# Performance work log

Measured on AMD Instinct MI355X. Metric: run time of the kernel, lower is better.

Reference implementation:

```python
"""One inference step (DEPTH layers) of a conditioned hybrid decoder trunk with two parallel token mixers and a squared-ReLU MLP, post-LayerNorm with DeepNorm residual scaling and adaLN (shift/scale/gate) conditioning.

Per layer, with residual stream x and per-sequence conditioning c:
  (sh1,sc1,g1,sh2,sc2,g2) = c @ w_ada + b_ada
  u   = x * (1 + sc1) + sh1
  [z_pool | x_conv | B | C | gate_pool | gate_conv] = u @ w_in   (one combined input projection)
  pool branch : causal multi-scale trailing-window mean (windows 2,4,8,16 on 4 channel groups, cumulative-sum form) minus token,
                per-group linear map, per-channel scale, projection to D_MODEL
  conv branch : B * dwconv3(C * x_conv) (causal depthwise width-3), projection to D_MODEL
  mix = (sigmoid(gate_pool) * pool + sigmoid(gate_conv) * conv) @ w_o
  x   = LN1(alpha * x + g1 * mix)
  x   = LN2(alpha * x + g2 * MLP(x * (1 + sc2) + sh2)),  MLP = relu(. W1 + b1)^2 W2 + b2

Inputs:
  x_prompt (BATCH, SEQ, D_MODEL), x_sample (DEC_BATCH, DEC_SEQ, D_MODEL)
  state_pool (DEPTH, DEC_BATCH, POOL_HIST, POOL_WIDTH): last 15 pooling-branch input rows per sample sequence
  state_conv (DEPTH, DEC_BATCH, CONV_HIST, CONV_WIDTH): last 2 gated conv input rows (C * x_conv) per sample sequence
  c_prompt (BATCH, D_MODEL), c_sample (DEC_BATCH, D_MODEL), then weights stacked over DEPTH.
Output tuple:
  y_prompt          (BATCH, SEQ, D_MODEL)
  y_sample          (DEC_BATCH, DEC_SEQ, D_MODEL)
  new_pool_prompt   (DEPTH, BATCH, POOL_HIST, POOL_WIDTH)
  new_conv_prompt   (DEPTH, BATCH, CONV_HIST, CONV_WIDTH)
  new_pool_sample   (DEPTH, DEC_BATCH, POOL_HIST, POOL_WIDTH)
  new_conv_sample   (DEPTH, DEC_BATCH, CONV_HIST, CONV_WIDTH)
"""
import jax, jax.numpy as jnp
from jax import lax

D_MODEL = 2048
BATCH = 4
SEQ = 2048
DEPTH = 1
DEC_BATCH = 128
DEC_SEQ = 1
PAST_LEN = 16384

POOL_WIDTH = D_MODEL // 2
POOL_WINDOWS = (2, 4, 8, 16)
N_POOL_GROUPS = len(POOL_WINDOWS)
POOL_GROUP = POOL_WIDTH // N_POOL_GROUPS
POOL_HIST = max(POOL_WINDOWS) - 1
CONV_WIDTH = D_MODEL // 2
CONV_K = 3
CONV_HIST = CONV_K - 1
D_FF = 4 * D_MODEL
IN_WIDTH = POOL_WIDTH + 3 * CONV_WIDTH + 2 * D_MODEL
N_ADA = 6
ALPHA = (2 * DEPTH) ** 0.25
BETA = (8 * DEPTH) ** -0.25
LN_EPS = 1e-5


def _layernorm(x, g, b):
    xf = x.astype(jnp.float32)
    mu = jnp.mean(xf, axis=-1, keepdims=True)
    var = jnp.mean(jnp.square(xf - mu), axis=-1, keepdims=True)
    y = (xf - mu) * lax.rsqrt(var + LN_EPS)
    return (y * g.astype(jnp.float32) + b.astype(jnp.float32)).astype(x.dtype)


def _pool_mixer(z, hist, pos, grp_w, scale):
    L = z.shape[1]
    zz = jnp.concatenate([hist.astype(z.dtype), z], axis=1)
    zf = zz.astype(jnp.float32)
    cs = jnp.concatenate([jnp.zeros_like(zf[:, :1]), jnp.cumsum(zf, axis=1)], axis=1)
    upper = cs[:, POOL_HIST + 1:]
    means = []
    for g, w in enumerate(POOL_WINDOWS):
        sl = slice(g * POOL_GROUP, (g + 1) * POOL_GROUP)
        lower = cs[:, POOL_HIST + 1 - w: POOL_HIST + 1 - w + L, sl]
        cnt = jnp.minimum(w, pos + 1).astype(jnp.float32)
        means.append((upper[..., sl] - lower) / cnt[None, :, None])
    pooled = (jnp.concatenate(means, axis=-1) - z.astype(jnp.float32)).astype(z.dtype)
    B = z.shape[0]
    pg = pooled.reshape(B, L, N_POOL_GROUPS, POOL_GROUP)
    out = jnp.einsum('blgi,gio->blgo', pg, grp_w).reshape(B, L, POOL_WIDTH) * scale
    return out, zz[:, -POOL_HIST:]


def _short_conv(v, hist, conv_w):
    L = v.shape[1]
    vv = jnp.concatenate([hist.astype(v.dtype), v], axis=1)
    out = conv_w[0] * vv[:, 0:L]
    for k in range(1, CONV_K):
        out = out + conv_w[k] * vv[:, k:k + L]
    return out, vv[:, -CONV_HIST:]


def _layer(x, c, pool_hist, conv_hist, pos, w_ada, b_ada, w_in, pool_grp_w, pool_scale, conv_w,
           w_pool_up, w_conv_up, w_o, ln1_g, ln1_b, w_ff1, b_ff1, w_ff2, b_ff2, ln2_g, ln2_b):
    ada = (c @ w_ada + b_ada)[:, None, :]
    sh1, sc1, g1, sh2, sc2, g2 = jnp.split(ada, N_ADA, axis=-1)
    u = x * (1 + sc1) + sh1
    proj = u @ w_in
    o1 = POOL_WIDTH
    o2 = o1 + CONV_WIDTH
    o3 = o2 + CONV_WIDTH
    o4 = o3 + CONV_WIDTH
    o5 = o4 + D_MODEL
    z_p, x_c, b_c, c_c, gate_p, gate_c = jnp.split(proj, [o1, o2, o3, o4, o5], axis=-1)
    y_p, new_pool = _pool_mixer(z_p, pool_hist, pos, pool_grp_w, pool_scale)
    y_p = y_p @ w_pool_up
    y_c, new_conv = _short_conv(c_c * x_c, conv_hist, conv_w)
    y_c = (b_c * y_c) @ w_conv_up
    mixed = (jax.nn.sigmoid(gate_p) * y_p + jax.nn.sigmoid(gate_c) * y_c) @ w_o
    x = _layernorm(ALPHA * x + g1 * mixed, ln1_g, ln1_b)
    u2 = x * (1 + sc2) + sh2
    h = jnp.square(jax.nn.relu(u2 @ w_ff1 + b_ff1))
    x = _layernorm(ALPHA * x + g2 * (h @ w_ff2 + b_ff2), ln2_g, ln2_b)
    return x, new_pool, new_conv


def setup_inputs(seed: int = 0) -> dict:
    key = jax.random.key(seed)
    ks = jax.random.split(key, 32)
    f32 = jnp.float32

    def nrm(k, shape, s):
        return jax.random.normal(k, shape, f32) * s

    d = {}
    d["x_prompt"] = nrm(ks[0], (BATCH, SEQ, D_MODEL), 1.0)
    d["x_sample"] = nrm(ks[1], (DEC_BATCH, DEC_SEQ, D_MODEL), 1.0)
    d["state_pool"] = nrm(ks[2], (DEPTH, DEC_BATCH, POOL_HIST, POOL_WIDTH), 1.0)
    d["state_conv"] = nrm(ks[3], (DEPTH, DEC_BATCH, CONV_HIST, CONV_WIDTH), 1.0)
    d["c_prompt"] = nrm(ks[4], (BATCH, D_MODEL), 1.0)
    d["c_sample"] = nrm(ks[5], (DEC_BATCH, D_MODEL), 1.0)
    d["w_ada"] = nrm(ks[6], (DEPTH, D_MODEL, N_ADA * D_MODEL), 0.3 * D_MODEL ** -0.5)
    d["b_ada"] = nrm(ks[7], (DEPTH, N_ADA * D_MODEL), 0.02)
    d["w_in"] = nrm(ks[8], (DEPTH, D_MODEL, IN_WIDTH), D_MODEL ** -0.5)
    d["pool_grp_w"] = nrm(ks[9], (DEPTH, N_POOL_GROUPS, POOL_GROUP, POOL_GROUP), POOL_GROUP ** -0.5)
    d["pool_scale"] = 1.0 + nrm(ks[10], (DEPTH, POOL_WIDTH), 0.1)
    d["conv_w"] = nrm(ks[11], (DEPTH, CONV_K, CONV_WIDTH), CONV_K ** -0.5)
    d["w_pool_up"] = nrm(ks[12], (DEPTH, POOL_WIDTH, D_MODEL), POOL_WIDTH ** -0.5)
    d["w_conv_up"] = nrm(ks[13], (DEPTH, CONV_WIDTH, D_MODEL), CONV_WIDTH ** -0.5)
    d["w_o"] = nrm(ks[14], (DEPTH, D_MODEL, D_MODEL), BETA * D_MODEL ** -0.5)
    d["ln1_g"] = 1.0 + nrm(ks[15], (DEPTH, D_MODEL), 0.05)
    d["ln1_b"] = nrm(ks[16], (DEPTH, D_MODEL), 0.02)
    d["w_ff1"] = nrm(ks[17], (DEPTH, D_MODEL, D_FF), D_MODEL ** -0.5)
    d["b_ff1"] = nrm(ks[18], (DEPTH, D_FF), 0.02)
    d["w_ff2"] = nrm(ks[19], (DEPTH, D_FF, D_MODEL), BETA * D_FF ** -0.5)
    d["b_ff2"] = nrm(ks[20], (DEPTH, D_MODEL), 0.02)
    d["ln2_g"] = 1.0 + nrm(ks[21], (DEPTH, D_MODEL), 0.05)
    d["ln2_b"] = nrm(ks[22], (DEPTH, D_MODEL), 0.02)
    return d


def reference(x_prompt, x_sample, state_pool, state_conv, c_prompt, c_sample,
              w_ada, b_ada, w_in, pool_grp_w, pool_scale, conv_w, w_pool_up, w_conv_up, w_o,
              ln1_g, ln1_b, w_ff1, b_ff1, w_ff2, b_ff2, ln2_g, ln2_b):
    pos_prompt = jnp.arange(SEQ, dtype=jnp.int32)
    pos_sample = PAST_LEN + jnp.arange(x_sample.shape[1], dtype=jnp.int32)
    nb = x_prompt.shape[0]
    zero_pool = jnp.zeros((nb, POOL_HIST, POOL_WIDTH), x_prompt.dtype)
    zero_conv = jnp.zeros((nb, CONV_HIST, CONV_WIDTH), x_prompt.dtype)
    xp, xs = x_prompt, x_sample
    pool_p, conv_p, pool_s, conv_s = [], [], [], []
    for l in range(DEPTH):
        lw = (w_ada[l], b_ada[l], w_in[l], pool_grp_w[l], pool_scale[l], conv_w[l],
              w_pool_up[l], w_conv_up[l], w_o[l], ln1_g[l], ln1_b[l],
              w_ff1[l], b_ff1[l], w_ff2[l], b_ff2[l], ln2_g[l], ln2_b[l])
        xp, npp, ncp = _layer(xp, c_prompt, zero_pool, zero_conv, pos_prompt, *lw)
        xs, nps, ncs = _layer(xs, c_sample, state_pool[l], state_conv[l], pos_sample, *lw)
        pool_p.append(npp)
        conv_p.append(ncp)
        pool_s.append(nps)
        conv_s.append(ncs)
    return (xp, xs, jnp.stack(pool_p), jnp.stack(conv_p), jnp.stack(pool_s), jnp.stack(conv_s))
```

## Files before the change

### kernel.hip

```cpp
#include <hip/hip_runtime.h>
#include <cstdio>
#include <cstdint>

#define LAS __attribute__((address_space(3)))
typedef unsigned short bf16_t;
typedef short bf16x8 __attribute__((ext_vector_type(8)));
typedef float f32x4 __attribute__((ext_vector_type(4)));
typedef float f32x2 __attribute__((ext_vector_type(2)));
typedef unsigned u32x4 __attribute__((ext_vector_type(4)));
typedef unsigned u32x2 __attribute__((ext_vector_type(2)));

constexpr int D = 2048, NB = 4, SEQ = 2048, NS = 128;
constexpr int MP = NB * SEQ;
constexpr int MV = MP + NS;
constexpr int MPAD = 8448;
constexpr int PW = 1024, CW = 1024, DFF = 8192, INW = 8192, NADA = 6 * D, NCOND = NB + NS;
constexpr float ALPHA = 1.18920711500272f;
constexpr float LN_EPS = 1e-5f;
constexpr int NADAP = 256 * 64;
__device__ __forceinline__ int adac(int n) { return n + 16 * (n / 48); }

constexpr size_t MiB = 1u << 20;
constexpr size_t WS_CTL = 0;
constexpr size_t WS_ADA = 352 * MiB;
// ... 318 lines not shown
#pragma unroll
    for (int r = 0; r < 8; ++r) { const int idx = tid + r * 512, row = idx >> 6, c4 = idx & 63;
        *(LAS f32x4*)(As + row * AP + c4 * 4) = *(const f32x4*)(a.pool_grp_w + ((size_t)(g * 256 + i0 + row)) * 256 + c4 * 4); }
    const int lane = tid & 63, wave = tid >> 6, fr = lane & 15, kq = lane >> 4, mt = wave >> 1, np = (wave & 1) * 2;
    f32x4 acc[2] = {(f32x4){0.f, 0.f, 0.f, 0.f}, (f32x4){0.f, 0.f, 0.f, 0.f}};
#pragma unroll 1
    for (int h = 0; h < 2; ++h) {
        __syncthreads();
#pragma unroll
        for (int r = 0; r < 4; ++r) { const int idx = tid + r * 512, o = idx >> 4, c4 = idx & 15;
            const float sc = a.pool_scale[g * 256 + h * 128 + o];
            *(LAS f32x4*)(Bs + o * BP + c4 * 4) = *(const f32x4*)(a.w_pool_up + (size_t)(g * 256 + h * 128 + o) * D + n0 + c4 * 4) * sc; }
        __syncthreads();
#pragma unroll 8
        for (int o4 = 0; o4 < 32; ++o4) {
            const float av = As[(mt * 16 + fr) * AP + h * 128 + o4 * 4 + kq];
            const float b0 = Bs[(o4 * 4 + kq) * BP + np * 16 + fr], b1 = Bs[(o4 * 4 + kq) * BP + np * 16 + 16 + fr];
            acc[0] = __builtin_amdgcn_mfma_f32_16x16x4f32(av, b0, acc[0], 0, 0, 0);
            acc[1] = __builtin_amdgcn_mfma_f32_16x16x4f32(av, b1, acc[1], 0, 0, 0);
        }
    }
#pragma unroll
    for (int t = 0; t < 2; ++t)
        *(u32x2*)(WT + (size_t)(n0 + (np + t) * 16 + fr) * PW + g * 256 + i0 + mt * 16 + kq * 4) = (u32x2){pk2(acc[t][0], acc[t][1]), pk2(acc[t][2], acc[t][3])};
    __syncthreads();
}

__device__ __forceinline__ void p1_modulate(const Args& a, const float* ada, bf16_t* U, int gw, int NGW, int lane) {
    if (NGW >= 2 * 8 * NS && (gw & 1) == 0 && (gw >> 1) < 8 * NS) {
        const int r = MP + (gw >> 4), c = ((gw >> 1) & 7) * 256 + 4 * lane;
        const float* ar = ada + (size_t)cond_row(r) * NADAP;
        const f32x4 v = *(const f32x4*)(a.x_sample + (size_t)(r - MP) * D + c) * (*(const f32x4*)(ar + adac(D + c)) + 1.f) + *(const f32x4*)(ar + adac(c));
        *(u32x2*)(U + (size_t)r * D + c) = (u32x2){pk2(v[0], v[1]), pk2(v[2], v[3])};
    }
    for (int r = gw; r < (NGW >= 2 * 8 * NS ? MP : MV); r += NGW) {
        u32x2* o8 = (u32x2*)(U + (size_t)r * D) + lane;
        const f32x4* xr = (const f32x4*)x_rowp(a.x_prompt, a.x_sample, r) + lane;
        const float* ar = ada + (size_t)cond_row(r) * NADAP;
#pragma unroll
        for (int j = 0; j < 8; ++j) { const int c = 4 * (lane + 64 * j); const f32x4 v = __builtin_nontemporal_load(xr + 64 * j) * (*(const f32x4*)(ar + adac(D + c)) + 1.f) + *(const f32x4*)(ar + adac(c));
            o8[64 * j] = (u32x2){pk2(v[0], v[1]), pk2(v[2], v[3])}; }
    }
}

__device__ __forceinline__ void p3_mixer(const Args& a, const bf16_t* proj, bf16_t* PRE, bf16_t* CIN, int tid) {
    const int j0 = 2 * tid, wave = tid >> 6, W = 2 << (wave >> 1);
    const f32x2 cw0 = *(const f32x2*)(a.conv_w + j0), cw1 = *(const f32x2*)(a.conv_w + CW + j0), cw2 = *(const f32x2*)(a.conv_w + 2 * CW + j0);
    float* const npp = a.out + O_NPP; float* const ncp = a.out + O_NCP; float* const nps = a.out + O_NPS; float* const ncs = a.out + O_NCS;
    for (int it = blockIdx.x; it < 384; it += gridDim.x) {
        if (it < 256) {
            const int b = it >> 6, s0 = (it & 63) * 32;
            const bf16_t* pb = proj + (size_t)(b * SEQ) * INW + j0;
            float S0 = 0.f, S1 = 0.f;
            for (int i = 1; i < W; ++i) { const int s = s0 - i; if (s >= 0) { const unsigned w = *(const unsigned*)(pb + (size_t)s * INW); S0 += bflo(w); S1 += bfhi(w); } }
            float v1a = 0.f, v1b = 0.f, v2a = 0.f, v2b = 0.f;
            if (s0 >= 1) { const bf16_t* p = pb + (size_t)(s0 - 1) * INW; const unsigned wx = *(const unsigned*)(p + 1024), wc = *(const unsigned*)(p + 3072); v1a = bflo(wc) * bflo(wx); v1b = bfhi(wc) * bfhi(wx); }
            if (s0 >= 2) { const bf16_t* p = pb + (size_t)(s0 - 2) * INW; const unsigned wx = *(const unsigned*)(p + 1024), wc = *(const unsigned*)(p + 3072); v2a = bflo(wc) * bflo(wx); v2b = bfhi(wc) * bfhi(wx); }
#pragma unroll 4
            for (int s = s0; s < s0 + 32; ++s) {
                const bf16_t* p = pb + (size_t)s * INW;
                const unsigned wz = *(const unsigned*)p, wx = *(const unsigned*)(p + 1024), wb = *(const unsigned*)(p + 2048), wc = *(const unsigned*)(p + 3072);
                const float z0 = bflo(wz), z1 = bfhi(wz);
                S0 += z0; S1 += z1;
                const int cnt = (s + 1 < W) ? s + 1 : W; const float fc = (float)cnt;
                const float p0 = S0 / fc - z0, p1 = S1 / fc - z1;
                const int so = s - W + 1;
                if (so >= 0) { const unsigned wo = *(const unsigned*)(pb + (size_t)so * INW); S0 -= bflo(wo); S1 -= bfhi(wo); }
                const float va = bflo(wc) * bflo(wx), vb = bfhi(wc) * bfhi(wx);
                const float ya = cw0[0] * v2a + cw1[0] * v1a + cw2[0] * va, yb = cw0[1] * v2b + cw1[1] * v1b + cw2[1] * vb;
                const size_t row = (size_t)(b * SEQ + s);
                *(unsigned*)(PRE + row * PW + j0) = pk2(p0, p1);
                *(unsigned*)(CIN + row * CW + j0) = pk2(bflo(wb) * ya, bfhi(wb) * yb);
                if (s >= SEQ - 15) *(f32x2*)(npp + ((size_t)(b * 15 + s - (SEQ - 15))) * PW + j0) = (f32x2){z0, z1};
                if (s >= SEQ - 2) *(f32x2*)(ncp + ((size_t)(b * 2 + s - (SEQ - 2))) * CW + j0) = (f32x2){va, vb};
                v2a = v1a; v2b = v1b; v1a = va; v1b = vb;
            }
        } else {
            const int b = it - 256; const size_t row = (size_t)(MP + b);
            const bf16_t* p = proj + row * INW + j0;
            const unsigned wz = *(const unsigned*)p, wx = *(const unsigned*)(p + 1024), wb = *(const unsigned*)(p + 2048), wc = *(const unsigned*)(p + 3072);
            const float z0 = bflo(wz), z1 = bfhi(wz);
            const float* sp = a.state_pool + (size_t)b * 15 * PW + j0;
            float S0 = z0, S1 = z1;
            for (int i = 1; i < W; ++i) { const f32x2 h = *(const f32x2*)(sp + (size_t)(15 - i) * PW); S0 += h[0]; S1 += h[1]; }
            const float fc = (float)W;
            *(unsigned*)(PRE + row * PW + j0) = pk2(S0 / fc - z0, S1 / fc - z1);
            const f32x2 h0 = *(const f32x2*)(a.state_conv + (size_t)(b * 2) * CW + j0), h1 = *(const f32x2*)(a.state_conv + (size_t)(b * 2 + 1) * CW + j0);
            const float va = bflo(wc) * bflo(wx), vb = bfhi(wc) * bfhi(wx);
            const float ya = cw0[0] * h0[0] + cw1[0] * h1[0] + cw2[0] * va, yb = cw0[1] * h0[1] + cw1[1] * h1[1] + cw2[1] * vb;
            *(unsigned*)(CIN + row * CW + j0) = pk2(bflo(wb) * ya, bfhi(wb) * yb);
#pragma unroll
            for (int r = 0; r < 14; ++r) *(f32x2*)(nps + ((size_t)(b * 15 + r)) * PW + j0) = *(const f32x2*)(sp + (size_t)(r + 1) * PW);
            *(f32x2*)(nps + ((size_t)(b * 15 + 14)) * PW + j0) = (f32x2){z0, z1};
            *(f32x2*)(ncs + ((size_t)(b * 2)) * CW + j0) = h1;
            *(f32x2*)(ncs + ((size_t)(b * 2 + 1)) * CW + j0) = (f32x2){va, vb};
        }
    }
}

__device__ __forceinline__ void ln_row(f32x4 (&v)[8], const f32x4 (&g4)[8], const f32x4 (&b4)[8]) {
    float s = 0.f;
#pragma unroll
    for (int j = 0; j < 8; ++j) s += (v[j][0] + v[j][1]) + (v[j][2] + v[j][3]);
    const float mean = wave_sum(s) * (1.f / D); float s2 = 0.f;
#pragma unroll
    for (int j = 0; j < 8; ++j) { v[j] = v[j] - mean; s2 += (v[j][0] * v[j][0] + v[j][1] * v[j][1]) + (v[j][2] * v[j][2] + v[j][3] * v[j][3]); }
    const float rstd = 1.f / sqrtf(wave_sum(s2) * (1.f / D) + LN_EPS);
#pragma unroll
    for (int j = 0; j < 8; ++j) v[j] = v[j] * rstd * g4[j] + b4[j];
}
__device__ __forceinline__ void p6_ln1(const Args& a, const float* ada, float* res, const float* part, bf16_t* U, int gw, int NGW, int lane) {
    f32x4 lg[8], lb[8];
#pragma unroll
    for (int j = 0; j < 8; ++j) { lg[j] = ((const f32x4*)a.ln1_g + lane)[64 * j]; lb[j] = ((const f32x4*)a.ln1_b + lane)[64 * j]; }
    for (int r = gw, nr; r >= 0; r = nr) { nr = -1; if (r < MP) { nr = r + NGW; if (nr >= MP) nr = ((gw & 15) == 0 && (gw >> 4) < NS && NGW >= 16 * NS) ? MP + (gw >> 4) : ((NGW >= 16 * NS) ? -1 : (nr < MV ? nr : -1)); } else if (NGW < 16 * NS) { nr = r + NGW; if (nr >= MV) nr = -1; }
        u32x2* o8 = (u32x2*)(U + (size_t)r * D) + lane;
        f32x4* rr = (f32x4*)(res + (size_t)r * D) + lane;
        const float* ar = ada + (size_t)cond_row(r) * NADAP;
        f32x4 v[8];
        if (r < MP) {
#pragma unroll
            for (int j = 0; j < 8; ++j) v[j] = rr[64 * j];
        } else {
            const f32x4* xr = (const f32x4*)(a.x_sample + (size_t)(r - MP) * D) + lane;
#pragma unroll
            for (int j = 0; j < 8; ++j) { f32x4 sum = (f32x4){0.f, 0.f, 0.f, 0.f};
#pragma unroll
                for (int sl = 0; sl < 8; ++sl) sum += ((const f32x4*)(part + ((size_t)sl * NS + (r - MP)) * D) + lane)[64 * j];
                v[j] = xr[64 * j] * ALPHA + *(const f32x4*)(ar + adac(2 * D + 4 * (lane + 64 * j))) * sum; }
        }
        ln_row(v, lg, lb);
#pragma unroll
        for (int j = 0; j < 8; ++j) { const int c = 4 * (lane + 64 * j); rr[64 * j] = v[j]; const f32x4 t = v[j] * (*(const f32x4*)(ar + adac(4 * D + c)) + 1.f) + *(const f32x4*)(ar + adac(3 * D + c));
            o8[64 * j] = (u32x2){pk2(t[0], t[1]), pk2(t[2], t[3])}; }
    }
}
__device__ __forceinline__ void p9_ln2(const Args& a, const float* ada, const float* res, const float* part, int gw, int NGW, int lane) {
    f32x4 lg[8], lb[8];
#pragma unroll
    for (int j = 0; j < 8; ++j) { lg[j] = ((const f32x4*)a.ln2_g + lane)[64 * j]; lb[j] = ((const f32x4*)a.ln2_b + lane)[64 * j]; }
    for (int r = gw, nr; r >= 0; r = nr) { nr = -1; if (r < MP) { nr = r + NGW; if (nr >= MP) nr = ((gw & 15) == 0 && (gw >> 4) < NS && NGW >= 16 * NS) ? MP + (gw >> 4) : ((NGW >= 16 * NS) ? -1 : (nr < MV ? nr : -1)); } else if (NGW < 16 * NS) { nr = r + NGW; if (nr >= MV) nr = -1; }
        const f32x4* rr = (const f32x4*)(res + (size_t)r * D) + lane;
        f32x4 v[8];
#pragma unroll
        for (int j = 0; j < 8; ++j) v[j] = rr[64 * j];
        if (r >= MP) {
            const float* ar = ada + (size_t)cond_row(r) * NADAP;
#pragma unroll
            for (int j = 0; j < 8; ++j) { f32x4 sum = *((const f32x4*)a.b_ff2 + lane + 64 * j);
#pragma unroll
                for (int sl = 0; sl < 8; ++sl) sum += ((const f32x4*)(part + ((size_t)sl * NS + (r - MP)) * D) + lane)[64 * j];
                v[j] = v[j] * ALPHA + *(const f32x4*)(ar + adac(5 * D + 4 * (lane + 64 * j))) * sum; }
        }
        ln_row(v, lg, lb);
        f32x4* o = (f32x4*)(a.out + (r < MP ? O_YP + (size_t)r * D : O_YS + (size_t)(r - MP) * D)) + lane;
#pragma unroll
        for (int j = 0; j < 8; ++j) o[64 * j] = v[j];
    }
}

typedef f32x4 Acc128[4][2];
__device__ __forceinline__ void gemm128_core(Acc128& acc, LAS unsigned char* lds, const bf16_t* A, const bf16_t* Bt, const int K  , const int klen  ) {
    using namespace pg8;
    const int tid = threadIdx.x, wid = __builtin_amdgcn_readfirstlane(tid >> 6), lane = tid & 63, wr = wid >> 2, wc = wid & 3, fr = lane & 15, fq = lane >> 4;
    const int nt = klen / 64;
    unsigned voff[2];
#pragma unroll
    for (int i = 0; i < 2; ++i) { int R, C; stage_rc(tid * 16 + i * 8192, R, C); voff[i] = (unsigned)(R * K + C) * 2u; }
    const unsigned ldsw = (unsigned)wid * 1024u;
    const int aoff = lds_byte(wr * 64 + fr, fq * 8), boff = lds_byte(wc * 32 + fr, fq * 8);
    const char* pa = (const char*)A; const char* pb = (const char*)Bt;
#define G128_STAGE(st, kt) do { _Pragma("unroll") for (int _i = 0; _i < 2; ++_i) { \
        __builtin_amdgcn_global_load_lds((const unsigned*)(pa + (size_t)(kt) * 128 + voff[_i]), (LAS unsigned*)(lds + (st) * 32768 + ldsw + _i * 8192), 16, 0, 0); \
        __builtin_amdgcn_global_load_lds((const unsigned*)(pb + (size_t)(kt) * 128 + voff[_i]), (LAS unsigned*)(lds + (st) * 32768 + 16384 + ldsw + _i * 8192), 16, 0, 0); } } while (0)
    G128_STAGE(0, 0); G128_STAGE(1, 1 < nt ? 1 : nt - 1); G128_STAGE(2, 2 < nt ? 2 : nt - 1);
#pragma unroll 1
    for (int t = 0; t < nt; ++t) {
        asm volatile("s_waitcnt vmcnt(8)" ::: "memory");
        __builtin_amdgcn_s_barrier();
        asm volatile("" ::: "memory");
        { const int kt = t + 3 < nt ? t + 3 : nt - 1; G128_STAGE((t + 3) & 3, kt); }
        const LAS unsigned char* sa = lds + (t & 3) * 32768; const LAS unsigned char* sb = sa + 16384;
        bf16x8 af[4][2], bfr[2][2];
#pragma unroll
        for (int m = 0; m < 4; ++m)
#pragma unroll
            for (int k = 0; k < 2; ++k) af[m][k] = *(const LAS bf16x8*)(sa + aoff + m * 2048 + k * 1024);
#pragma unroll
        for (int n = 0; n < 2; ++n)
#pragma unroll
            for (int k = 0; k < 2; ++k) bfr[n][k] = *(const LAS bf16x8*)(sb + boff + n * 2048 + k * 1024);
#pragma unroll
        for (int m = 0; m < 4; ++m)
#pragma unroll
            for (int n = 0; n < 2; ++n)
#pragma unroll
                for (int k = 0; k < 2; ++k) acc[m][n] = __builtin_amdgcn_mfma_f32_16x16x32_bf16(bfr[n][k], af[m][k], acc[m][n], 0, 0, 0);
        asm volatile("s_waitcnt lgkmcnt(0)" ::: "memory");
    }
    asm volatile("s_waitcnt vmcnt(0)" ::: "memory");
    __builtin_amdgcn_s_barrier();
    asm volatile("" ::: "memory");
#undef G128_STAGE
}
__device__ __forceinline__ void zero128(Acc128& acc) {
#pragma unroll
    for (int m = 0; m < 4; ++m)
#pragma unroll
        for (int n = 0; n < 2; ++n) acc[m][n] = (f32x4){0.f, 0.f, 0.f, 0.f};
}
template <int MODE>
__device__ __forceinline__ void sample_gemm(const Args& a, LAS unsigned char* lds, const bf16_t* A0, const bf16_t* B0, const bf16_t* A1, const bf16_t* B1, const int K, const int N,
                                            const bf16_t* proj, bf16_t* Ob, float* res, const float* ada) {
    const int tid = threadIdx.x, wid = __builtin_amdgcn_readfirstlane(tid >> 6), lane = tid & 63, wr = wid >> 2, wc = wid & 3, fr = lane & 15, fq = lane >> 4;
    constexpr int NSL = (MODE >= 3) ? 8 : 1;
    for (int unit = blockIdx.x; unit < (N / 128) * NSL; unit += gridDim.x) {
        const int n0 = (unit / NSL) * 128, sl = unit % NSL, klen = K / NSL;
        Acc128 acc, acc2;
        zero128(acc);
        gemm128_core(acc, lds, A0 + (size_t)MP * K + sl * klen, B0 + (size_t)n0 * K + sl * klen, K, klen);
        if (MODE == 2) { zero128(acc2); gemm128_core(acc2, lds, A1 + (size_t)MP * K, B1 + (size_t)n0 * K, K, K); }
#pragma unroll
        for (int m = 0; m < 4; ++m) { const int ms = wr * 64 + m * 16 + fr; const size_t row = (size_t)(MP + ms);
#pragma unroll
            for (int n = 0; n < 2; ++n) { const int c = n0 + wc * 32 + n * 16 + 4 * fq; f32x4 v = acc[m][n];
                if (MODE == 0) { *(u32x2*)(Ob + row * INW + c) = (u32x2){pk2(v[0], v[1]), pk2(v[2], v[3])}; }
                else if (MODE == 1) { v = v + *(const f32x4*)(a.b_ff1 + c);
#pragma unroll
                    for (int j = 0; j < 4; ++j) { const float r = fmaxf(v[j], 0.f); v[j] = r * r; }
                    *(u32x2*)(Ob + row * DFF + c) = (u32x2){pk2(v[0], v[1]), pk2(v[2], v[3])}; }
                else if (MODE == 2) {
                    const u32x2 gpw = *(const u32x2*)(proj + row * INW + 4096 + c), gcw = *(const u32x2*)(proj + row * INW + 6144 + c);
                    const float gp[4] = {bflo(gpw.x), bfhi(gpw.x), bflo(gpw.y), bfhi(gpw.y)}, gc[4] = {bflo(gcw.x), bfhi(gcw.x), bflo(gcw.y), bfhi(gcw.y)};
                    float o[4];
#pragma unroll
                    for (int j = 0; j < 4; ++j) o[j] = v[j] / (1.f + __expf(-gp[j])) + acc2[m][n][j] / (1.f + __expf(-gc[j]));
                    *(u32x2*)(Ob + row * D + c) = (u32x2){pk2(o[0], o[1]), pk2(o[2], o[3])}; }
                else { *(f32x4*)(res + ((size_t)sl * NS + ms) * D + c) = v; }
            } }
    }
}

#define XB_TMO      128
#define XB_XCNT(j)  (256  + 64 * (j))
#define XB_XSUB(j)  (1280 + 64 * (j))
#define XB_XGEN(j)  (2304 + 64 * (j))
#define XB_TOP      3328
#define XB_TOPGEN   3392
#define XCD_BAR_WORDS 3456
#define XB_SPIN_CAP (1u << 18)
__device__ __forceinline__ unsigned xb_ld(unsigned* p)              { return __hip_atomic_load(p, __ATOMIC_RELAXED, __HIP_MEMORY_SCOPE_AGENT); }
__device__ __forceinline__ unsigned xb_add(unsigned* p, unsigned v) { return __hip_atomic_fetch_add(p, v, __ATOMIC_RELAXED, __HIP_MEMORY_SCOPE_AGENT); }
__device__ __forceinline__ unsigned xb_xcc_id() { return (unsigned)__builtin_amdgcn_s_getreg((3 << 11) | 20) & 0xFu; }
#define XB_SPIN(cond, bar) do { unsigned _sp = 0; while (cond) { __builtin_amdgcn_s_sleep(1); \
    if ((++_sp & 255u) == 0u) { if (xb_ld(&(bar)[XB_TMO])) break; if (_sp > XB_SPIN_CAP) { atomicAdd(&(bar)[XB_TMO], 1u); break; } } } } while (0)
struct XcdBarrier { unsigned* bar; unsigned x; volatile LAS unsigned* st; };
__device__ __forceinline__ XcdBarrier xcd_barrier_post(unsigned* bar, volatile LAS unsigned* st) {
    XcdBarrier b; b.bar = bar; b.x = xb_xcc_id(); b.st = st;
    if (threadIdx.x == 0) (void)xb_add(&bar[XB_XCNT(b.x)], 1u);
    return b;
}
__device__ __forceinline__ void xcd_barrier_complete(unsigned* bar, unsigned x, unsigned& nloc, unsigned& nx) {
    const unsigned G = gridDim.x * gridDim.y * gridDim.z;
    unsigned sum, cnt, mine, sp = 0u;
    for (;;) {
        sum = 0u; cnt = 0u; mine = 0u;
#pragma unroll
        for (unsigned j = 0; j < 16; ++j) { const unsigned c = xb_ld(&bar[XB_XCNT(j)]); sum += c; cnt += (c > 0u) ? 1u : 0u; mine = (j == x) ? c : mine; }
        if (sum == G) break;
        __builtin_amdgcn_s_sleep(1);
        if ((++sp & 255u) == 0u) { if (xb_ld(&bar[XB_TMO])) break; if (sp > XB_SPIN_CAP) { atomicAdd(&bar[XB_TMO], 1u); break; } }
    }
    nloc = mine > 0u ? mine : 1u; nx = cnt > 0u ? cnt : 1u;
}
__device__ __forceinline__ void xcd_barrier(const XcdBarrier& b) {
    asm volatile("s_waitcnt vmcnt(0)" ::: "memory");
    __syncthreads();
    if (threadIdx.x == 0) {
        unsigned* bar = b.bar;
        __builtin_amdgcn_s_waitcnt(0);
        unsigned nloc = b.st[0], nx = b.st[1];
        if (nloc == 0u) { xcd_barrier_complete(bar, b.x, nloc, nx); b.st[0] = nloc; b.st[1] = nx; }
        const unsigned old = xb_add(&bar[XB_XSUB(b.x)], 1u);
        const unsigned gen = old / nloc;
        if (old + 1u == (gen + 1u) * nloc) {
            __builtin_amdgcn_fence(__ATOMIC_RELEASE, "agent");
            asm volatile("s_waitcnt vmcnt(0)" ::: "memory");
            const unsigned og = xb_add(&bar[XB_TOP], 1u);
            const unsigned tg = og / nx;
            if (og + 1u == (tg + 1u) * nx) xb_add(&bar[XB_TOPGEN], 1u);
            else XB_SPIN(xb_ld(&bar[XB_TOPGEN]) == tg, bar);
            __builtin_amdgcn_fence(__ATOMIC_ACQUIRE, "agent");
            xb_add(&bar[XB_XGEN(b.x)], 1u);
            asm volatile("s_waitcnt vmcnt(0)" ::: "memory");
        } else {
            XB_SPIN(xb_ld(&bar[XB_XGEN(b.x)]) == gen, bar);
            __builtin_amdgcn_fence(__ATOMIC_ACQUIRE, "agent");
            asm volatile("s_waitcnt vmcnt(0)" ::: "memory");
        }
    }
    __syncthreads();
}

__device__ __forceinline__ void p0_all(const Args& a, LAS unsigned char* lds, int tid, int lane, int wave, int bx, int G) {
    unsigned char* ws = a.ws;
    float* ada = (float*)(ws + WS_ADA);
    bf16_t* WinT = (bf16_t*)(ws + WS_WIN); bf16_t* Wff1T = (bf16_t*)(ws + WS_WFF1); bf16_t* Wff2T = (bf16_t*)(ws + WS_WFF2); bf16_t* WoT = (bf16_t*)(ws + WS_WO);
    bf16_t* WupP = (bf16_t*)(ws + WS_WUPP); bf16_t* WupC = (bf16_t*)(ws + WS_WUPC);
    const int gw = bx * 8 + wave, NGW = G * 8;
    for (int it = bx; it < NADA / 48; it += G) p0_ada_item(a, ada, lds, it, wave, lane);
    for (int it = bx; it < 512; it += G) p0_weff_item(a, WupP, lds, it, tid);
    {
        LAS float* scr = (LAS float*)(lds + wave * 16384);
        constexpr int I_IN = (D / 64) * (INW / 32), I_F1 = (D / 64) * (DFF / 32), I_F2 = (DFF / 64) * (D / 32), I_O = (D / 64) * (D / 32), I_C = (CW / 64) * (D / 32);
        constexpr int NIT = I_IN + I_F1 + I_F2 + I_O + I_C;
        for (int it = gw; it < NIT; it += NGW) {
            int r = it;
            if (r < I_IN) { p0_transpose_item(a.w_in, D, INW, WinT, scr, r, lane); continue; } r -= I_IN;
            if (r < I_F1) { p0_transpose_item(a.w_ff1, D, DFF, Wff1T, scr, r, lane); continue; } r -= I_F1;
            if (r < I_F2) { p0_transpose_item(a.w_ff2, DFF, D, Wff2T, scr, r, lane); continue; } r -= I_F2;
            if (r < I_O) { p0_transpose_item(a.w_o, D, D, WoT, scr, r, lane); continue; } r -= I_O;
            p0_transpose_item(a.w_conv_up, CW, D, WupC, scr, r, lane);
        }
    }
}

__global__ void __launch_bounds__(512, 2) fwd_megakernel(Args a) {
    extern __shared__ __attribute__((aligned(16))) unsigned char lds_raw[];
    LAS unsigned char* lds = (LAS unsigned char*)lds_raw;
    const int tid = threadIdx.x, lane = tid & 63, wave = __builtin_amdgcn_readfirstlane(tid >> 6);
    const int G = gridDim.x, bx = blockIdx.x;
    const int gw = bx * 8 + wave, NGW = G * 8;
    unsigned char* ws = a.ws;
    float* ada = (float*)(ws + WS_ADA);
    unsigned* ctr = (unsigned*)(ws + WS_CTL);
    if (tid < 64) ((LAS unsigned*)(lds + MISC_OFF))[tid] = 0u;
    __syncthreads();
    const XcdBarrier xbar = xcd_barrier_post(ctr, (volatile LAS unsigned*)(lds + MISC_OFF));
#define GB() xcd_barrier(xbar)
    bf16_t* WinT = (bf16_t*)(ws + WS_WIN); bf16_t* Wff1T = (bf16_t*)(ws + WS_WFF1); bf16_t* Wff2T = (bf16_t*)(ws + WS_WFF2); bf16_t* WoT = (bf16_t*)(ws + WS_WO);
    bf16_t* WupP = (bf16_t*)(ws + WS_WUPP); bf16_t* WupC = (bf16_t*)(ws + WS_WUPC);
    bf16_t* U = (bf16_t*)(ws + WS_U); bf16_t* PROJ = (bf16_t*)(ws + WS_PROJ); float* RES = (float*)(ws + WS_RES);
    float* PART = (float*)(ws + WS_PART);
    bf16_t* PRE = (bf16_t*)(ws + WS_RES); bf16_t* CIN = (bf16_t*)(ws + WS_RES + WS_CIN_OFF);

    p0_all(a, lds, tid, lane, wave, bx, G);
    GB();
    p1_modulate(a, ada, U, gw, NGW, lane);
    GB();
    { pg8::Order S; S.init(MP, INW, G, bx, 1, U, WinT, U, WinT);
      pg8::EpiBf16<0> E{PROJ, INW, nullptr};
      pg8::gemm_phase(lds, D, S, E); }
    sample_gemm<0>(a, lds, U, WinT, U, WinT, D, INW, PROJ, PROJ, RES, ada);
    GB();
    p3_mixer(a, PROJ, PRE, CIN, tid);
    GB();
    { pg8::Order S; S.init(MP, D, G, bx, 2, PRE, WupP, CIN, WupC);
      pg8::EpiGate E{PROJ, U};
      pg8::gemm_phase(lds, PW, S, E); }
    sample_gemm<2>(a, lds, PRE, WupP, CIN, WupC, PW, D, PROJ, U, RES, ada);
    GB();
    { pg8::Order S; S.init(MP, D, G, bx, 1, U, WoT, U, WoT);
      pg8::EpiRes E{RES, a.x_prompt, ada, 2 * D, nullptr};
      pg8::gemm_phase(lds, D, S, E); }
    sample_gemm<3>(a, lds, U, WoT, U, WoT, D, D, PROJ, U, PART, ada);
    GB();
    p6_ln1(a, ada, RES, PART, U, gw, NGW, lane);
    GB();
    { pg8::Order S; S.init(MP, DFF, G, bx, 1, U, Wff1T, U, Wff1T);
      pg8::EpiBf16<1> E{PROJ, DFF, a.b_ff1};
      pg8::gemm_phase(lds, D, S, E); }
    sample_gemm<1>(a, lds, U, Wff1T, U, Wff1T, D, DFF, PROJ, PROJ, RES, ada);
    GB();
    { pg8::Order S; S.init(MP, D, G, bx, 1, PROJ, Wff2T, PROJ, Wff2T);
      pg8::EpiRes E{RES, RES, ada, 5 * D, a.b_ff2};
      pg8::gemm_phase(lds, DFF, S, E); }
    sample_gemm<4>(a, lds, PROJ, Wff2T, PROJ, Wff2T, DFF, D, PROJ, U, PART, ada);
    GB();
    p9_ln2(a, ada, RES, PART, gw, NGW, lane);
}

extern "C" void kernel_launch(void* const* d_in, const int* in_sizes, int n_in, void* d_out, int out_size, void* d_ws, size_t ws_size, hipStream_t stream) {
    static int grid = 0;
    if (grid == 0) {
        if (n_in != 23 || ws_size < WS_END) { fprintf(stderr, "kernel_launch: expected 23 inputs and >= %zu bytes of workspace; got %d, %zu\n", (size_t)WS_END, n_in, ws_size); grid = -1; return; }
        int dev = 0, cus = 0, per_cu = 0;
        hipGetDevice(&dev);
        hipDeviceGetAttribute(&cus, hipDeviceAttributeMultiprocessorCount, dev);
        if (hipFuncSetAttribute((const void*)fwd_megakernel, hipFuncAttributeMaxDynamicSharedMemorySize, LDS_BYTES) != hipSuccess) { fprintf(stderr, "kernel_launch: hipFuncSetAttribute failed\n"); grid = -1; return; }
        if (hipOccupancyMaxActiveBlocksPerMultiprocessor(&per_cu, (const void*)fwd_megakernel, 512, LDS_BYTES) != hipSuccess || per_cu < 1) { fprintf(stderr, "kernel_launch: occupancy query says %d blocks per CU\n", per_cu); (void)hipGetLastError(); per_cu = 1; }
        grid = cus;
        fprintf(stderr, "kernel_launch: cus %d per_cu %d grid %d\n", cus, per_cu, grid);
    }
    if (grid < 0) return;
    if (hipMemsetAsync((char*)d_ws + WS_CTL, 0, 16384, stream) != hipSuccess) { fprintf(stderr, "kernel_launch: memset failed\n"); return; }
    Args a{};
    const float** ap = (const float**)&a;
    for (int i = 0; i < 23; ++i) ap[i] = (const float*)d_in[i];
    a.out = (float*)d_out; a.ws = (unsigned char*)d_ws;
    void* args[] = {&a};
    hipError_t e = hipLaunchCooperativeKernel((const void*)fwd_megakernel, dim3(grid), dim3(512), args, LDS_BYTES, stream);
    if (e != hipSuccess) fprintf(stderr, "kernel_launch: cooperative launch failed: %s (grid %d)\n", hipGetErrorString(e), grid);
}
```

Before: 1.189 ms.

## Defer weight transposes into later phases to overlap with GEMM phases

Instead of transposing all weights (w_in, w_o, w_conv_up, w_ff1, w_ff2) in the prologue before the first grid barrier, only w_in and half of w_ff2 are transposed up front. The rest is spread into tail work after earlier GEMM phases, run by blocks not used by the small sample GEMM. Odd and even blocks also order the prologue work differently. The aim is to shorten the critical prologue and hide transpose traffic behind barrier waits, at the cost of more complex scheduling and possible load imbalance before barriers.

```diff
diff --git a/kernel.hip b/kernel.hip
--- a/kernel.hip
+++ b/kernel.hip
@@ -644,26 +644,40 @@
     __syncthreads();
 }
 
+constexpr int TB_O = (D / 64) * (INW / 32), TB_C = TB_O + (D / 64) * (D / 32), TB_F1 = TB_C + (CW / 64) * (D / 32), TB_F2 = TB_F1 + (D / 64) * (DFF / 32), TB_END = TB_F2 + (DFF / 64) * (D / 32);
+static_assert(TB_O == 8192 && TB_C == 10240 && TB_F1 == 11264 && TB_F2 == 19456 && TB_END == 27648, "item list");
+constexpr int TB_F2H = TB_F2 + (TB_END - TB_F2) / 2;
+__device__ __forceinline__ void tr_range(const Args& a, LAS unsigned char* lds, int lo1, int n1, int lo2, int n2, int widx, int nw, int wave, int lane) {
+    unsigned char* ws = a.ws;
+    bf16_t* WinT = (bf16_t*)(ws + WS_WIN); bf16_t* Wff1T = (bf16_t*)(ws + WS_WFF1); bf16_t* Wff2T = (bf16_t*)(ws + WS_WFF2); bf16_t* WoT = (bf16_t*)(ws + WS_WO); bf16_t* WupC = (bf16_t*)(ws + WS_WUPC);
+    LAS float* scr = (LAS float*)(lds + wave * 16384);
+    for (int v = widx; v < n1 + n2; v += nw) {
+        int r = v < n1 ? lo1 + v : lo2 + (v - n1);
+        if (r < TB_O) { p0_transpose_item(a.w_in, D, INW, WinT, scr, r, lane); continue; } r -= TB_O;
+        if (r < TB_C - TB_O) { p0_transpose_item(a.w_o, D, D, WoT, scr, r, lane); continue; } r -= TB_C - TB_O;
+        if (r < TB_F1 - TB_C) { p0_transpose_item(a.w_conv_up, CW, D, WupC, scr, r, lane); continue; } r -= TB_F1 - TB_C;
+        if (r < TB_F2 - TB_F1) { p0_transpose_item(a.w_ff1, D, DFF, Wff1T, scr, r, lane); continue; } r -= TB_F2 - TB_F1;
+        p0_transpose_item(a.w_ff2, DFF, D, Wff2T, scr, r, lane);
+    }
+}
+__device__ __forceinline__ void tr_tail(const Args& a, LAS unsigned char* lds, int lo, int n, int nunits, int wave, int lane) {
+    const int G = gridDim.x, bx = blockIdx.x, ns = nunits < G ? nunits : 0;
+    if (bx >= ns) tr_range(a, lds, lo, n, 0, 0, (bx - ns) * 8 + wave, (G - ns) * 8, wave, lane);
+}
 __device__ __forceinline__ void p0_all(const Args& a, LAS unsigned char* lds, int tid, int lane, int wave, int bx, int G) {
     unsigned char* ws = a.ws;
     float* ada = (float*)(ws + WS_ADA);
-    bf16_t* WinT = (bf16_t*)(ws + WS_WIN); bf16_t* Wff1T = (bf16_t*)(ws + WS_WFF1); bf16_t* Wff2T = (bf16_t*)(ws + WS_WFF2); bf16_t* WoT = (bf16_t*)(ws + WS_WO);
-    bf16_t* WupP = (bf16_t*)(ws + WS_WUPP); bf16_t* WupC = (bf16_t*)(ws + WS_WUPC);
+    bf16_t* WupP = (bf16_t*)(ws + WS_WUPP);
     const int gw = bx * 8 + wave, NGW = G * 8;
+    if (bx & 1) {
+    tr_range(a, lds, 0, TB_O, TB_F2H, TB_END - TB_F2H, gw, NGW, wave, lane);
+    __syncthreads();
     for (int it = bx; it < NADA / 48; it += G) p0_ada_item(a, ada, lds, it, wave, lane);
     for (int it = bx; it < 512; it += G) p0_weff_item(a, WupP, lds, it, tid);
-    {
-        LAS float* scr = (LAS float*)(lds + wave * 16384);
-        constexpr int I_IN = (D / 64) * (INW / 32), I_F1 = (D / 64) * (DFF / 32), I_F2 = (DFF / 64) * (D / 32), I_O = (D / 64) * (D / 32), I_C = (CW / 64) * (D / 32);
-        constexpr int NIT = I_IN + I_F1 + I_F2 + I_O + I_C;
-        for (int it = gw; it < NIT; it += NGW) {
-            int r = it;
-            if (r < I_IN) { p0_transpose_item(a.w_in, D, INW, WinT, scr, r, lane); continue; } r -= I_IN;
-            if (r < I_F1) { p0_transpose_item(a.w_ff1, D, DFF, Wff1T, scr, r, lane); continue; } r -= I_F1;
-            if (r < I_F2) { p0_transpose_item(a.w_ff2, DFF, D, Wff2T, scr, r, lane); continue; } r -= I_F2;
-            if (r < I_O) { p0_transpose_item(a.w_o, D, D, WoT, scr, r, lane); continue; } r -= I_O;
-            p0_transpose_item(a.w_conv_up, CW, D, WupC, scr, r, lane);
-        }
+    } else {
+    for (int it = bx; it < NADA / 48; it += G) p0_ada_item(a, ada, lds, it, wave, lane);
+    for (int it = bx; it < 512; it += G) p0_weff_item(a, WupP, lds, it, tid);
+    tr_range(a, lds, 0, TB_O, TB_F2H, TB_END - TB_F2H, gw, NGW, wave, lane);
     }
 }
 
@@ -694,6 +708,7 @@
       pg8::EpiBf16<0> E{PROJ, INW, nullptr};
       pg8::gemm_phase(lds, D, S, E); }
     sample_gemm<0>(a, lds, U, WinT, U, WinT, D, INW, PROJ, PROJ, RES, ada);
+    tr_tail(a, lds, TB_O, TB_F1 - TB_O, INW / 128, wave, lane);
     GB();
     p3_mixer(a, PROJ, PRE, CIN, tid);
     GB();
@@ -701,6 +716,7 @@
       pg8::EpiGate E{PROJ, U};
       pg8::gemm_phase(lds, PW, S, E); }
     sample_gemm<2>(a, lds, PRE, WupP, CIN, WupC, PW, D, PROJ, U, RES, ada);
+    tr_tail(a, lds, TB_F1, TB_F2 - TB_F1, D / 128, wave, lane);
     GB();
     { pg8::Order S; S.init(MP, D, G, bx, 1, U, WoT, U, WoT);
       pg8::EpiRes E{RES, a.x_prompt, ada, 2 * D, nullptr};
@@ -713,6 +729,7 @@
       pg8::EpiBf16<1> E{PROJ, DFF, a.b_ff1};
       pg8::gemm_phase(lds, D, S, E); }
     sample_gemm<1>(a, lds, U, Wff1T, U, Wff1T, D, DFF, PROJ, PROJ, RES, ada);
+    tr_tail(a, lds, TB_F2, TB_F2H - TB_F2, DFF / 128, wave, lane);
     GB();
     { pg8::Order S; S.init(MP, D, G, bx, 1, PROJ, Wff2T, PROJ, Wff2T);
       pg8::EpiRes E{RES, RES, ada, 5 * D, a.b_ff2};
```

Measured after the change: 1.165 ms. 2.0% less time.
